# Performance work log

Hardware: AMD Instinct MI355X
Metric: run time of the kernel (lower is better)

## Reference

```python
"""Hybrid bidirectional encoder trunk: 2 layers with sandwich RMSNorm.

Layer 0 (even): one combined input projection D_MODEL -> 1536 columns split into
  mixer A (chunked gMLP spatial gating, 4 head groups x 128 ch, u/v halves) and
  mixer B (multi-scale centred mean pooling minus identity, 4 channel groups x 128 ch,
  windows 2/4/8/16), outputs concatenated (1024) -> one output projection.
Layer 1 (odd): mixer C, gated short convolution y = W_out(B * conv3(C * h)).
Every layer is followed by a dense SwiGLU FFN. Each sub-layer: x + RMSNorm_post(f(RMSNorm_pre(x))).

Inputs:  x_prompt (BATCH, SEQ, D_MODEL), x_sample (DEC_BATCH, DEC_SEQ, D_MODEL), weights.
Outputs: (y_prompt (BATCH, SEQ, D_MODEL), y_sample (DEC_BATCH, DEC_SEQ, D_MODEL)).
"""
import jax, jax.numpy as jnp
from jax import lax

D_MODEL = 1024
BATCH = 8
SEQ = 4096
DEPTH = 2
DEC_BATCH = 4
DEC_SEQ = 4096

CHUNK = 128
A_HEADS = 4
A_HEAD_DIM = 128
A_WIDTH = A_HEADS * A_HEAD_DIM
B_WINDOWS = (2, 4, 8, 16)
B_GROUPS = len(B_WINDOWS)
B_GROUP_DIM = 128
B_WIDTH = B_GROUPS * B_GROUP_DIM
AB_IN = 2 * A_WIDTH + B_WIDTH
AB_OUT = A_WIDTH + B_WIDTH
C_WIDTH = D_MODEL
CONV_W = 3
D_FF = -(-8 * D_MODEL // (3 * 256)) * 256
N_AB_LAYERS = (DEPTH + 1) // 2
N_C_LAYERS = DEPTH // 2
EPS = 1e-6


def rmsnorm(x, g):
    xf = x.astype(jnp.float32)
    y = xf * lax.rsqrt(jnp.mean(xf * xf, axis=-1, keepdims=True) + EPS)
    return (y * g.astype(jnp.float32)).astype(x.dtype)


def chunk_spatial_gate(u, v, g_v, w_s, b_s):
    bn, s, _ = v.shape
    n_c = s // CHUNK
    vf = v.reshape(bn, n_c, CHUNK, A_HEADS, A_HEAD_DIM).astype(jnp.float32)
    mu = jnp.mean(vf, axis=-1, keepdims=True)
    var = jnp.mean(jnp.square(vf - mu), axis=-1, keepdims=True)
    vn = ((vf - mu) * lax.rsqrt(var + EPS) * g_v.reshape(A_HEADS, A_HEAD_DIM).astype(jnp.float32)).astype(v.dtype)
    mixed = jnp.einsum('hpq,bcqhd->bcphd', w_s, vn) + jnp.transpose(b_s)[:, :, None]
    return u * mixed.reshape(bn, s, A_WIDTH)


def multiscale_pool(z, w_pool, pool_scale):
    s = z.shape[1]
    pos = jnp.arange(s)
    outs = []
    for gi, w in enumerate(B_WINDOWS):
        h = w // 2
        zg = z[..., gi * B_GROUP_DIM:(gi + 1) * B_GROUP_DIM].astype(jnp.float32)
        cs = jnp.cumsum(jnp.pad(zg, ((0, 0), (h + 1, h), (0, 0))), axis=1)
        win_sum = cs[:, w:w + s] - cs[:, 0:s]
        count = (jnp.minimum(pos + h, s) - jnp.maximum(pos - h, 0)).astype(jnp.float32)
        r = (win_sum / count[None, :, None] - zg).astype(z.dtype)
        outs.append(jnp.einsum('bsc,cd->bsd', r, w_pool[gi]))
    return jnp.concatenate(outs, axis=-1) * pool_scale


def mixer_ab(x, w_in, g_v, w_s, b_s, w_pool, pool_scale, w_out):
    hcomb = jnp.einsum('bsd,de->bse', x, w_in)
    u = jax.nn.gelu(hcomb[..., :A_WIDTH])
    v = jax.nn.gelu(hcomb[..., A_WIDTH:2 * A_WIDTH])
    z = hcomb[..., 2 * A_WIDTH:]
    a = chunk_spatial_gate(u, v, g_v, w_s, b_s)
    b = multiscale_pool(z, w_pool, pool_scale)
    return jnp.einsum('bse,ed->bsd', jnp.concatenate([a, b], axis=-1), w_out)


def mixer_c(x, w_in, conv_w, w_out):
    s = x.shape[1]
    hcomb = jnp.einsum('bsd,de->bse', x, w_in)
    gate_b = hcomb[..., :C_WIDTH]
    gate_c = hcomb[..., C_WIDTH:2 * C_WIDTH]
    hv = hcomb[..., 2 * C_WIDTH:]
    t = jnp.pad(gate_c * hv, ((0, 0), (1, 1), (0, 0)))
    conv = t[:, 0:s] * conv_w[0] + t[:, 1:s + 1] * conv_w[1] + t[:, 2:s + 2] * conv_w[2]
    return jnp.einsum('bse,ed->bsd', gate_b * conv, w_out)


def swiglu(x, w_gate, w_up, w_down):
    hg = jnp.einsum('bsd,df->bsf', x, w_gate)
    hu = jnp.einsum('bsd,df->bsf', x, w_up)
    return jnp.einsum('bsf,fd->bsd', jax.nn.silu(hg) * hu, w_down)


def trunk(x, norm_g, ab_w_in, ab_v_norm_g, ab_w_spatial, ab_b_spatial, ab_w_pool,
          ab_pool_scale, ab_w_out, c_w_in, c_conv_w, c_w_out, ffn_w_gate, ffn_w_up, ffn_w_down):
    for layer in range(DEPTH):
        g = norm_g[layer]
        h = rmsnorm(x, g[0])
        i = layer // 2
        if layer % 2 == 0:
            h = mixer_ab(h, ab_w_in[i], ab_v_norm_g[i], ab_w_spatial[i], ab_b_spatial[i],
                         ab_w_pool[i], ab_pool_scale[i], ab_w_out[i])
        else:
            h = mixer_c(h, c_w_in[i], c_conv_w[i], c_w_out[i])
        x = x + rmsnorm(h, g[1])
        h = swiglu(rmsnorm(x, g[2]), ffn_w_gate[layer], ffn_w_up[layer], ffn_w_down[layer])
        x = x + rmsnorm(h, g[3])
    return x


def setup_inputs(seed: int = 0) -> dict:
    key = jax.random.key(seed)
    ks = jax.random.split(key, 17)
    f32 = jnp.float32
    nrm = lambda k, shape, scale: jax.random.normal(k, shape, f32) * scale
    return {
        "x_prompt": jax.random.normal(ks[0], (BATCH, SEQ, D_MODEL), f32),
        "x_sample": jax.random.normal(ks[1], (DEC_BATCH, DEC_SEQ, D_MODEL), f32),
        "norm_g": 1.0 + nrm(ks[2], (DEPTH, 4, D_MODEL), 0.02),
        "ab_w_in": nrm(ks[3], (N_AB_LAYERS, D_MODEL, AB_IN), D_MODEL ** -0.5),
        "ab_v_norm_g": 1.0 + nrm(ks[4], (N_AB_LAYERS, A_WIDTH), 0.02),
        "ab_w_spatial": nrm(ks[5], (N_AB_LAYERS, A_HEADS, CHUNK, CHUNK), CHUNK ** -0.5),
        "ab_b_spatial": 1.0 + nrm(ks[6], (N_AB_LAYERS, A_HEADS, CHUNK), 0.02),
        "ab_w_pool": nrm(ks[7], (N_AB_LAYERS, B_GROUPS, B_GROUP_DIM, B_GROUP_DIM), B_GROUP_DIM ** -0.5),
        "ab_pool_scale": 1.0 + nrm(ks[8], (N_AB_LAYERS, B_WIDTH), 0.02),
        "ab_w_out": nrm(ks[9], (N_AB_LAYERS, AB_OUT, D_MODEL), AB_OUT ** -0.5),
        "c_w_in": nrm(ks[10], (N_C_LAYERS, D_MODEL, 3 * C_WIDTH), D_MODEL ** -0.5),
        "c_conv_w": nrm(ks[11], (N_C_LAYERS, CONV_W, C_WIDTH), CONV_W ** -0.5),
        "c_w_out": nrm(ks[12], (N_C_LAYERS, C_WIDTH, D_MODEL), C_WIDTH ** -0.5),
        "ffn_w_gate": nrm(ks[13], (DEPTH, D_MODEL, D_FF), D_MODEL ** -0.5),
        "ffn_w_up": nrm(ks[14], (DEPTH, D_MODEL, D_FF), D_MODEL ** -0.5),
        "ffn_w_down": nrm(ks[15], (DEPTH, D_FF, D_MODEL), D_FF ** -0.5),
    }


def reference(x_prompt, x_sample, norm_g, ab_w_in, ab_v_norm_g, ab_w_spatial, ab_b_spatial,
              ab_w_pool, ab_pool_scale, ab_w_out, c_w_in, c_conv_w, c_w_out,
              ffn_w_gate, ffn_w_up, ffn_w_down):
    y_prompt = trunk(x_prompt, norm_g, ab_w_in, ab_v_norm_g, ab_w_spatial, ab_b_spatial, ab_w_pool,
                     ab_pool_scale, ab_w_out, c_w_in, c_conv_w, c_w_out, ffn_w_gate, ffn_w_up, ffn_w_down)
    y_sample = trunk(x_sample, norm_g, ab_w_in, ab_v_norm_g, ab_w_spatial, ab_b_spatial, ab_w_pool,
                     ab_pool_scale, ab_w_out, c_w_in, c_conv_w, c_w_out, ffn_w_gate, ffn_w_up, ffn_w_down)
    return (y_prompt, y_sample)
```

## Files before the change

kernel.hip:

```cpp
#include <hip/hip_runtime.h>
#include <hip/hip_cooperative_groups.h>
#include <cstdio>
#include <cstdint>
namespace cg = cooperative_groups;

namespace pg8 {
#define PG8_LAS __attribute__((address_space(3)))
typedef unsigned short bf16_t;
typedef short bf16x8 __attribute__((ext_vector_type(8)));
typedef float f32x4 __attribute__((ext_vector_type(4)));
typedef unsigned u32x4 __attribute__((ext_vector_type(4)));
typedef unsigned u32x2 __attribute__((ext_vector_type(2)));
constexpr int BM = 256, BK = 64, HALF = 128, HTB = HALF * BK * 2  , STAGE_BYTES = 8 * HTB, NXCD = 8, WGM = 8;

__host__ __device__ __forceinline__ int lds_byte(int r, int c) { const int st = (r >> 4) * 2 + (c >> 5), rr = r & 15, cc = c & 31, ob = rr * 64 + cc * 2; return st * 1024 + (ob ^ (((ob >> 9) & 1) << 5)); }
__host__ __device__ __forceinline__ void stage_rc(int b, int& R, int& C) { const int st = b / 1024, sb = b % 1024, swz = sb ^ (((sb >> 9) & 1) << 5); R = (st >> 1) * 16 + swz / 64; C = (st & 1) * 32 + (swz % 64) / 2; }
__host__ __device__ __forceinline__ int perm32(int rho) { const int n = rho >> 4, i = rho & 15; return 8 * (i >> 2) + 4 * n + (i & 3); }

struct Unit { int pm, pn; };
struct Gemm { const bf16_t* A; const bf16_t* Bt; int M, N, K; };

struct StaticOrder {
    int nM, nN, nwg, G, c;
    __host__ __device__ void init(int M, int N, int G_, int c_) { nM = M / BM; nN = N / BM; nwg = nM * nN; G = G_; c = c_; }
    __host__ __device__ bool next(int i, Unit& u) const {
        const long L = (long)i * G + c; if (L >= nwg) return false;
        int wgid = (int)L; { const int q = nwg / NXCD, r = nwg % NXCD, xcd = wgid % NXCD, off = wgid / NXCD; wgid = (xcd < r ? xcd * (q + 1) : r * (q + 1) + (xcd - r) * q) + off; }
        const int nig = WGM * nN, gid = wgid / nig, fm = gid * WGM, gsz = (nM - fm) < WGM ? (nM - fm) : WGM;
        u.pm = fm + ((wgid % nig) % gsz); u.pn = (wgid % nig) / gsz; return true;
    }
    __device__ __forceinline__ void a_ready(const Unit&) const {}
    __device__ __forceinline__ void done(const Unit&) const {}
};

__device__ __forceinline__ unsigned cvt_pk_bf16(float lo, float hi) { unsigned r; asm volatile("v_cvt_pk_bf16_f32 %0, %1, %2" : "=v"(r) : "v"(lo), "v"(hi)); return r; }
__device__ __forceinline__ u32x4 pack8(const f32x4 v0, const f32x4 v1) { u32x4 w; w.x = cvt_pk_bf16(v0[0], v0[1]); w.y = cvt_pk_bf16(v0[2], v0[3]); w.z = cvt_pk_bf16(v1[0], v1[1]); w.w = cvt_pk_bf16(v1[2], v1[3]); return w; }
__device__ __forceinline__ float gelu_tanh(float x) { const float t = x * (1.0f + 0.044715f * x * x) * (-2.302208198f); return x * __builtin_amdgcn_rcpf(1.0f + __builtin_amdgcn_exp2f(t)); }
__device__ __forceinline__ float silu_f(float x) { return x * __builtin_amdgcn_rcpf(1.0f + __builtin_amdgcn_exp2f(x * (-1.4426950409f))); }
__device__ __forceinline__ f32x4 gelu4(const f32x4 v) { return (f32x4){gelu_tanh(v[0]), gelu_tanh(v[1]), gelu_tanh(v[2]), gelu_tanh(v[3])}; }
__device__ __forceinline__ f32x4 silu4(const f32x4 v) { return (f32x4){silu_f(v[0]), silu_f(v[1]), silu_f(v[2]), silu_f(v[3])}; }

struct EpiAct {
    static constexpr bool PERM = true, AFTER_DRAIN = false;
    bf16_t* O; int ldc; int n_act;
    __device__ __forceinline__ void operator()(const f32x4 (&acc)[2][2][4][2], const Unit& u, int wr, int wc, int fr, int fq) const {
        const int row0 = u.pm * BM + wr * 64 + fr, col0 = u.pn * BM + wc * 32 + 8 * fq; const bool act = u.pn < n_act;
#pragma unroll
        for (int ai = 0; ai < 2; ++ai)
#pragma unroll
            for (int m = 0; m < 4; ++m) { bf16_t* rowp = O + (size_t)(row0 + ai * HALF + m * 16) * ldc + col0;
#pragma unroll
                for (int bj = 0; bj < 2; ++bj) { f32x4 v0 = acc[ai][bj][m][0], v1 = acc[ai][bj][m][1];
                    if (act) { v0 = gelu4(v0); v1 = gelu4(v1); }
                    *(u32x4*)(rowp + bj * HALF) = pack8(v0, v1); } }
    }
};
struct EpiStats {
    static constexpr bool PERM = true, AFTER_DRAIN = false;
    bf16_t* O; float* part;
    __device__ __forceinline__ void operator()(const f32x4 (&acc)[2][2][4][2], const Unit& u, int wr, int wc, int fr, int fq) const {
        const int row0 = u.pm * BM + wr * 64 + fr, col0 = u.pn * BM + wc * 32 + 8 * fq;
#pragma unroll
        for (int ai = 0; ai < 2; ++ai)
#pragma unroll
            for (int m = 0; m < 4; ++m) { const int row = row0 + ai * HALF + m * 16; bf16_t* rowp = O + (size_t)row * 1024 + col0; float s = 0.f;
#pragma unroll
                for (int bj = 0; bj < 2; ++bj) { const f32x4 v0 = acc[ai][bj][m][0], v1 = acc[ai][bj][m][1];
                    s += (v0[0] * v0[0] + v0[1] * v0[1]) + (v0[2] * v0[2] + v0[3] * v0[3]) + (v1[0] * v1[0] + v1[1] * v1[1]) + (v1[2] * v1[2] + v1[3] * v1[3]);
                    *(u32x4*)(rowp + bj * HALF) = pack8(v0, v1); }
                s += __shfl_xor(s, 16); s += __shfl_xor(s, 32);
                if (fq == 0) part[(size_t)row * 16 + u.pn * 4 + wc] = s; }
    }
};
struct EpiSwiglu {
    static constexpr bool PERM = true, AFTER_DRAIN = false;
    bf16_t* O; int ldc;
    __device__ __forceinline__ void operator()(const f32x4 (&acc)[2][2][4][2], const Unit& u, int wr, int wc, int fr, int fq) const {
        const int row0 = u.pm * BM + wr * 64 + fr, col0 = u.pn * HALF + wc * 32 + 8 * fq;
#pragma unroll
        for (int ai = 0; ai < 2; ++ai)
#pragma unroll
            for (int m = 0; m < 4; ++m) { bf16_t* rowp = O + (size_t)(row0 + ai * HALF + m * 16) * ldc + col0;
                const f32x4 v0 = silu4(acc[ai][0][m][0]) * acc[ai][1][m][0], v1 = silu4(acc[ai][0][m][1]) * acc[ai][1][m][1];
                *(u32x4*)rowp = pack8(v0, v1); }
    }
};
struct EpiMulSplit {
    static constexpr bool PERM = true, AFTER_DRAIN = false;
    bf16_t* T; bf16_t* GB;
    __device__ __forceinline__ void operator()(const f32x4 (&acc)[2][2][4][2], const Unit& u, int wr, int wc, int fr, int fq) const {
        const int row0 = u.pm * BM + wr * 64 + fr;
        if (u.pn < 8) { const int col0 = u.pn * HALF + wc * 32 + 8 * fq;
#pragma unroll
            for (int ai = 0; ai < 2; ++ai)
#pragma unroll
                for (int m = 0; m < 4; ++m) { bf16_t* rowp = T + (size_t)(row0 + ai * HALF + m * 16) * 1024 + col0;
                    *(u32x4*)rowp = pack8(acc[ai][0][m][0] * acc[ai][1][m][0], acc[ai][0][m][1] * acc[ai][1][m][1]); }
        } else { const int col0 = (u.pn - 8) * BM + wc * 32 + 8 * fq;
#pragma unroll
            for (int ai = 0; ai < 2; ++ai)
#pragma unroll
                for (int m = 0; m < 4; ++m) { bf16_t* rowp = GB + (size_t)(row0 + ai * HALF + m * 16) * 1024 + col0;
#pragma unroll
                    for (int bj = 0; bj < 2; ++bj) *(u32x4*)(rowp + bj * HALF) = pack8(acc[ai][bj][m][0], acc[ai][bj][m][1]); }
        }
    }
};

template <class Epi, class Sched, bool ALIGN_EPI = false, bool SP2 = false>
__device__ __forceinline__ void gemm_phase(PG8_LAS unsigned char* lds, const Gemm g, const Sched& S, const Epi& E) {
    const int tid = threadIdx.x, wid = __builtin_amdgcn_readfirstlane(tid >> 6), lane = tid & 63, wr = wid >> 2, wc = wid & 3, fr = lane & 15, fq = lane >> 4;
    const int K = g.K, nt = K / BK;
    unsigned voffA[2], voffB[2];
#pragma unroll
    for (int i = 0; i < 2; ++i) { int R, C; stage_rc(tid * 16 + i * 8192, R, C); const int Rb = Epi::PERM ? ((R & ~31) + perm32(R & 31)) : R;
        voffA[i] = (unsigned)(R * K + C) * 2u; voffB[i] = (unsigned)(Rb * K + C) * 2u; }
    const size_t kstep = (size_t)(BK * 2);
    const size_t hstep = (size_t)HALF * K * 2;
    const size_t tstep = 2 * hstep;
    const unsigned ldsw = (unsigned)wid * 1024u;
    const int aoff = lds_byte(wr * 64 + fr, fq * 8), boff = lds_byte(wc * 32 + fr, fq * 8);
#define PG8_SA(b, h) (((b) * 2 + (h)) * HTB)
#define PG8_SB(b, h) ((4 + (b) * 2 + (h)) * HTB)
#define PG8_STAGE(bufoff, gbase, voff) do { _Pragma("unroll") for (int _i = 0; _i < 2; ++_i) \
        __builtin_amdgcn_global_load_lds((const unsigned*)((const char*)(gbase) + (voff)[_i]), (PG8_LAS unsigned*)(lds + (bufoff) + ldsw + _i * 8192), 16, 0, 0); } while (0)
#define PG8_LDA(dst, b, h) do { _Pragma("unroll") for (int m = 0; m < 4; ++m) _Pragma("unroll") for (int k = 0; k < 2; ++k) dst[m][k] = *(const PG8_LAS bf16x8*)(lds + PG8_SA(b, h) + aoff + m * 2048 + k * 1024); } while (0)
#define PG8_LDB(dst, b, h) do { _Pragma("unroll") for (int n = 0; n < 2; ++n) _Pragma("unroll") for (int k = 0; k < 2; ++k) dst[n][k] = *(const PG8_LAS bf16x8*)(lds + PG8_SB(b, h) + boff + n * 2048 + k * 1024); } while (0)
#define PG8_MMA(ai, bj, At, Bt) do { __builtin_amdgcn_s_setprio(1); _Pragma("unroll") for (int m = 0; m < 4; ++m) _Pragma("unroll") for (int n = 0; n < 2; ++n) _Pragma("unroll") for (int k = 0; k < 2; ++k) \
        acc[ai][bj][m][n] = __builtin_amdgcn_mfma_f32_16x16x32_bf16(Bt[n][k], At[m][k], acc[ai][bj][m][n], 0, 0, 0); __builtin_amdgcn_s_setprio(0); } while (0)
#define PG8_WAIT_V(n) asm volatile("s_waitcnt vmcnt(" #n ")" ::: "memory")
#define PG8_WAIT_L(n) asm volatile("s_waitcnt lgkmcnt(" #n ")" ::: "memory")
#define PG8_BAR __builtin_amdgcn_s_barrier()
#define PG8_SCHED __builtin_amdgcn_sched_barrier(0)
    Unit cur, nxt; int ui = 0;
    if (!S.next(0, cur)) return;
    f32x4 acc[2][2][4][2];
#pragma unroll
    for (int a = 0; a < 2; ++a)
#pragma unroll
        for (int b = 0; b < 2; ++b)
#pragma unroll
            for (int m = 0; m < 4; ++m)
#pragma unroll
                for (int n = 0; n < 2; ++n) acc[a][b][m][n] = (f32x4){0.f, 0.f, 0.f, 0.f};
    bf16x8 At[4][2], B0[2][2], B1[2][2];
    const char* cA = (const char*)g.A + (size_t)cur.pm * tstep; const char* cB = (const char*)g.Bt + (size_t)cur.pn * tstep;
    S.a_ready(cur);
    if constexpr (SP2) {
        PG8_STAGE(PG8_SB(0, 0), cB, voffB); PG8_STAGE(PG8_SB(0, 1), cB + hstep, voffB); PG8_STAGE(PG8_SA(0, 0), cA, voffA); PG8_STAGE(PG8_SA(0, 1), cA + hstep, voffA);
        if (wr == 1) PG8_BAR;
        PG8_WAIT_V(2); PG8_BAR;
        PG8_STAGE(PG8_SB(1, 0), cB + kstep, voffB); PG8_STAGE(PG8_SA(1, 0), cA + kstep, voffA); PG8_STAGE(PG8_SB(1, 1), cB + hstep + kstep, voffB);
        PG8_WAIT_V(6); PG8_BAR;
    } else {
        PG8_STAGE(PG8_SB(0, 0), cB, voffB); PG8_STAGE(PG8_SA(0, 0), cA, voffA); PG8_STAGE(PG8_SB(0, 1), cB + hstep, voffB); PG8_STAGE(PG8_SA(0, 1), cA + hstep, voffA);
        if (wr == 1) PG8_BAR;
        PG8_WAIT_V(4); PG8_BAR;
        PG8_STAGE(PG8_SB(1, 0), cB + kstep, voffB); PG8_STAGE(PG8_SA(1, 0), cA + kstep, voffA); PG8_STAGE(PG8_SB(1, 1), cB + hstep + kstep, voffB);
        PG8_WAIT_V(6); PG8_BAR;
    }
    for (;;) {
        const bool has_next = S.next(ui + 1, nxt);
        const char* nA = has_next ? (const char*)g.A + (size_t)nxt.pm * tstep : cA; const char* nB = has_next ? (const char*)g.Bt + (size_t)nxt.pn * tstep : cB;
        for (int t = 0; t < nt; t += 2) {
            const bool last = (t == nt - 2);
            const char* a1 = cA + (size_t)(t + 1) * kstep;
            const char* a2 = last ? nA : cA + (size_t)(t + 2) * kstep; const char* b2 = last ? nB : cB + (size_t)(t + 2) * kstep;
            const char* a3 = a2 + kstep; const char* b3 = b2 + kstep;
            if (last && has_next) S.a_ready(nxt);
            if constexpr (SP2) {
            PG8_LDB(B0, 0, 0); PG8_LDB(B1, 0, 1); PG8_SCHED; PG8_LDA(At, 0, 0); PG8_STAGE(PG8_SA(1, 1), a1 + hstep, voffA);
            PG8_WAIT_V(8); PG8_WAIT_L(0); PG8_BAR; PG8_MMA(0, 0, At, B0); PG8_MMA(0, 1, At, B1); PG8_BAR; PG8_SCHED;
            PG8_LDA(At, 0, 1); PG8_STAGE(PG8_SB(0, 0), b2, voffB); PG8_STAGE(PG8_SB(0, 1), b2 + hstep, voffB); PG8_STAGE(PG8_SA(0, 0), a2, voffA);
            PG8_WAIT_V(8); PG8_WAIT_L(0); PG8_BAR; PG8_MMA(1, 0, At, B0); PG8_MMA(1, 1, At, B1); PG8_BAR; PG8_SCHED;
            PG8_LDB(B0, 1, 0); PG8_LDB(B1, 1, 1); PG8_SCHED; PG8_LDA(At, 1, 0); PG8_STAGE(PG8_SA(0, 1), a2 + hstep, voffA);
            PG8_WAIT_V(8); PG8_WAIT_L(0); PG8_BAR; PG8_MMA(0, 0, At, B0); PG8_MMA(0, 1, At, B1); PG8_BAR; PG8_SCHED;
            PG8_LDA(At, 1, 1); PG8_STAGE(PG8_SB(1, 0), b3, voffB); PG8_STAGE(PG8_SB(1, 1), b3 + hstep, voffB); PG8_STAGE(PG8_SA(1, 0), a3, voffA);
            PG8_WAIT_V(8); PG8_WAIT_L(0); PG8_BAR; PG8_MMA(1, 0, At, B0); PG8_MMA(1, 1, At, B1); PG8_BAR; PG8_SCHED;
            } else {
            PG8_LDB(B0, 0, 0); PG8_SCHED; PG8_LDA(At, 0, 0); PG8_STAGE(PG8_SA(1, 1), a1 + hstep, voffA);
            PG8_WAIT_L(8); PG8_BAR; PG8_WAIT_L(0); PG8_MMA(0, 0, At, B0); PG8_BAR; PG8_SCHED;
            PG8_LDB(B1, 0, 1); PG8_STAGE(PG8_SB(0, 0), b2, voffB);
            PG8_BAR; PG8_WAIT_L(0); PG8_MMA(0, 1, At, B1); PG8_BAR;
            PG8_LDA(At, 0, 1); PG8_STAGE(PG8_SA(0, 0), a2, voffA);
            PG8_BAR; PG8_WAIT_L(0); PG8_MMA(1, 0, At, B0); PG8_BAR; PG8_SCHED;
            PG8_STAGE(PG8_SB(0, 1), b2 + hstep, voffB);
            PG8_WAIT_V(6); PG8_BAR; PG8_MMA(1, 1, At, B1); PG8_BAR;
            PG8_LDB(B0, 1, 0); PG8_SCHED; PG8_LDA(At, 1, 0); PG8_STAGE(PG8_SA(0, 1), a2 + hstep, voffA);
            PG8_WAIT_L(8); PG8_BAR; PG8_WAIT_L(0); PG8_MMA(0, 0, At, B0); PG8_BAR; PG8_SCHED;
            PG8_LDB(B1, 1, 1); PG8_STAGE(PG8_SB(1, 0), b3, voffB);
            PG8_BAR; PG8_WAIT_L(0); PG8_MMA(0, 1, At, B1); PG8_BAR;
            PG8_LDA(At, 1, 1); PG8_STAGE(PG8_SA(1, 0), a3, voffA);
            PG8_BAR; PG8_WAIT_L(0); PG8_MMA(1, 0, At, B0); PG8_BAR; PG8_SCHED;
            PG8_STAGE(PG8_SB(1, 1), b3 + hstep, voffB);
            PG8_WAIT_V(6); PG8_BAR; PG8_MMA(1, 1, At, B1); PG8_BAR;
            }
        }
        if constexpr (ALIGN_EPI) { if (wr == 0) PG8_BAR; }
        if constexpr (!Epi::AFTER_DRAIN) { E(acc, cur, wr, wc, fr, fq); S.done(cur); }
        if (!has_next) break;
#pragma unroll
        for (int a = 0; a < 2; ++a)
#pragma unroll
            for (int b = 0; b < 2; ++b)
#pragma unroll
                for (int m = 0; m < 4; ++m)
#pragma unroll
                    for (int n = 0; n < 2; ++n) acc[a][b][m][n] = (f32x4){0.f, 0.f, 0.f, 0.f};
        cur = nxt; cA = nA; cB = nB; ++ui;
        if constexpr (ALIGN_EPI) { if (wr == 1) PG8_BAR; }
    }
    PG8_WAIT_V(0);
    if constexpr (!ALIGN_EPI) { if (wr == 0) PG8_BAR; }
    PG8_BAR;
#undef PG8_SA
#undef PG8_SB
#undef PG8_STAGE
#undef PG8_LDA
#undef PG8_LDB
#undef PG8_MMA
#undef PG8_WAIT_V
#undef PG8_WAIT_L
#undef PG8_BAR
#undef PG8_SCHED
}
}

constexpr int D = 1024, SEQ = 4096, MP = 8 * SEQ, MS = 4 * SEQ, M = MP + MS;
constexpr int AB_IN = 1536, FF = 2816, CIN = 3072;
constexpr float EPS = 1e-6f;
constexpr int NWAVES = 8, NTHR = 512;

constexpr size_t MiB = 1u << 20;
constexpr size_t WS_WSB = 1 * MiB, WS_WPT = 1 * MiB + 128 * 1024;
constexpr size_t WS_W1 = 2 * MiB, WS_WO0 = 5 * MiB, WS_WGU0 = 7 * MiB, WS_WD0 = 18 * MiB, WS_WCI = 24 * MiB, WS_WCO = 30 * MiB, WS_WGU1 = 32 * MiB, WS_WD1 = 43 * MiB;
constexpr size_t WS_PART = 49 * MiB;
constexpr size_t WS_HF = 52 * MiB;
constexpr size_t WS_HC = WS_HF, WS_T = WS_HF, WS_GB = WS_HF + 96 * MiB;
constexpr size_t WS_HN = 316 * MiB;
constexpr size_t WS_MB = 412 * MiB;
constexpr size_t WS_END = 508 * MiB;
static_assert(WS_WD1 + (size_t)D * FF * 2 <= WS_PART && WS_PART + (size_t)M * 64 <= WS_HF && WS_HF + (size_t)M * FF * 2 <= WS_HN && WS_HN + (size_t)M * D * 2 <= WS_MB && WS_MB + (size_t)M * D * 2 <= WS_END, "d_ws map");
static_assert(WS_HC + (size_t)M * AB_IN * 2 <= WS_HN && WS_GB + (size_t)M * D * 2 <= WS_HN, "overlay map");

constexpr int LDS_BYTES = 147456;

#define LAS __attribute__((address_space(3)))
typedef unsigned short bf16;
typedef float f32x4 __attribute__((ext_vector_type(4)));
typedef unsigned u32x4 __attribute__((ext_vector_type(4)));
typedef unsigned u32x2 __attribute__((ext_vector_type(2)));
typedef short bf16x8 __attribute__((ext_vector_type(8)));
#define LDS_WAIT() asm volatile("s_waitcnt lgkmcnt(0)" ::: "memory")
__device__ __forceinline__ unsigned f2bf(float f) { unsigned u = __builtin_bit_cast(unsigned, f); return (u + 0x7fffu + ((u >> 16) & 1u)) >> 16; }
__device__ __forceinline__ unsigned pk2(float lo, float hi) { return f2bf(lo) | (f2bf(hi) << 16); }
__device__ __forceinline__ float bflo(unsigned u) { return __uint_as_float(u << 16); }
__device__ __forceinline__ float bfhi(unsigned u) { return __uint_as_float(u & 0xffff0000u); }
__device__ __forceinline__ float wave_sum(float v) {
#pragma unroll
    for (int o = 1; o < 64; o <<= 1) v += __shfl_xor(v, o);
    return v;
}

struct Frame {
    LAS unsigned char* lds;
    int tid, lane, wave, G;
    const float* in[16]; float* out; unsigned char* ws;
};

__device__ __forceinline__ int map_row(int mode, int n0) {
    if (mode == 0) return n0;
    if (mode == 1) return 256 * (n0 >> 7) + (n0 & 127);
    if (mode == 2) return 256 * (n0 >> 7) + 128 + (n0 & 127);
    if (n0 < 1024) return 2048 + n0;
    if (n0 < 2048) { const int j = n0 - 1024; return 256 * (j >> 7) + (j & 127); }
    { const int j = n0 - 2048; return 256 * (j >> 7) + 128 + (j & 127); }
}
__device__ __forceinline__ void p0_transpose_item(const float* W, int K, int N, bf16* WT, int mode, LAS float* scr, int item, int lane) {
    const int nblk = N / 32, kb = item / nblk, nb = item % nblk, k0 = 64 * kb, n0 = 32 * nb; const int drow0 = map_row(mode, n0);
#pragma unroll 8
    for (int i = 0; i < 32; ++i) { const int kk = 2 * i + (lane >> 5); scr[kk * 33 + (lane & 31)] = W[(size_t)(k0 + kk) * N + n0 + (lane & 31)]; }
    LDS_WAIT(); asm volatile("" ::: "memory");
    const int c = lane & 7;
#pragma unroll
    for (int j = 0; j < 4; ++j) { const int n = (lane >> 3) + 8 * j; const LAS float* s = scr + (8 * c) * 33 + n;
        u32x4 o; o.x = pk2(s[0 * 33], s[1 * 33]); o.y = pk2(s[2 * 33], s[3 * 33]); o.z = pk2(s[4 * 33], s[5 * 33]); o.w = pk2(s[6 * 33], s[7 * 33]);
        *(u32x4*)(WT + (size_t)(drow0 + n) * K + k0 + 8 * c) = o; }
    LDS_WAIT(); asm volatile("" ::: "memory");
}

template <int MODE>
__device__ __forceinline__ void norm_phase(const Frame& F, const float* gpost, const float* gpre) {
    const int lane = F.lane, c0 = 8 * lane; const int gw = blockIdx.x * NWAVES + F.wave, NGW = F.G * NWAVES;
    const bf16* MBp = (const bf16*)(F.ws + WS_MB); const float* part = (const float*)(F.ws + WS_PART); bf16* HN = (bf16*)(F.ws + WS_HN);
    f32x4 gp[4], gn[4];
#pragma unroll
    for (int j = 0; j < 4; ++j) { const int c = c0 + (j >> 1) * 512 + (j & 1) * 4;
        gp[j] = (MODE != 0) ? *(const f32x4*)(gpost + c) : (f32x4){0.f, 0.f, 0.f, 0.f};
        gn[j] = (MODE != 3) ? *(const f32x4*)(gpre + c) : (f32x4){0.f, 0.f, 0.f, 0.f}; }
    for (int row = gw; row < M; row += NGW) {
        const float* xr = (MODE <= 1) ? (row < MP ? F.in[0] + (size_t)row * D : F.in[1] + (size_t)(row - MP) * D) : F.out + (size_t)row * D;
        f32x4 x[4];
#pragma unroll
        for (int j = 0; j < 4; ++j) x[j] = *(const f32x4*)(xr + c0 + (j >> 1) * 512 + (j & 1) * 4);
        if (MODE != 0) {
            const bf16* mr = MBp + (size_t)row * D;
            const u32x4 m0 = *(const u32x4*)(mr + c0), m1 = *(const u32x4*)(mr + 512 + c0);
            const float ps = lane < 16 ? part[(size_t)row * 16 + lane] : 0.f;
            const float rstd = 1.0f / sqrtf(wave_sum(ps) * (1.0f / D) + EPS);
            x[0] += (f32x4){bflo(m0.x), bfhi(m0.x), bflo(m0.y), bfhi(m0.y)} * rstd * gp[0];
            x[1] += (f32x4){bflo(m0.z), bfhi(m0.z), bflo(m0.w), bfhi(m0.w)} * rstd * gp[1];
            x[2] += (f32x4){bflo(m1.x), bfhi(m1.x), bflo(m1.y), bfhi(m1.y)} * rstd * gp[2];
            x[3] += (f32x4){bflo(m1.z), bfhi(m1.z), bflo(m1.w), bfhi(m1.w)} * rstd * gp[3];
            float* orow = F.out + (size_t)row * D;
#pragma unroll
            for (int j = 0; j < 4; ++j) *(f32x4*)(orow + c0 + (j >> 1) * 512 + (j & 1) * 4) = x[j];
        }
        if (MODE != 3) {
            float s2 = 0.f;
#pragma unroll
            for (int j = 0; j < 4; ++j) s2 += (x[j][0] * x[j][0] + x[j][1] * x[j][1]) + (x[j][2] * x[j][2] + x[j][3] * x[j][3]);
            const float r2 = 1.0f / sqrtf(wave_sum(s2) * (1.0f / D) + EPS);
            bf16* hr = HN + (size_t)row * D;
#pragma unroll
            for (int h = 0; h < 2; ++h) { const f32x4 a = x[2 * h] * r2 * gn[2 * h], b = x[2 * h + 1] * r2 * gn[2 * h + 1];
                u32x4 o; o.x = pk2(a[0], a[1]); o.y = pk2(a[2], a[3]); o.z = pk2(b[0], b[1]); o.w = pk2(b[2], b[3]);
                *(u32x4*)(hr + c0 + h * 512) = o; }
        }
    }
}

__device__ __forceinline__ void p0_prologue(const Frame& F) {
    LAS float* scr = (LAS float*)(F.lds + F.wave * 16384);
    const int gw = blockIdx.x * NWAVES + F.wave, NGW = F.G * NWAVES;
    constexpr int I_W1 = 16 * 48, I_SQ = 16 * 32, I_GU = 16 * 88, I_DN = 44 * 32, I_CI = 16 * 96;
    constexpr int NITEMS = I_W1 + I_SQ + 2 * (2 * I_GU + I_DN) + I_CI + I_SQ;
    for (int it = gw; it < NITEMS; it += NGW) {
        int r = it; const float* W; int K, N, mode; size_t off;
        if (r < I_W1) { W = F.in[3]; K = D; N = AB_IN; mode = 0; off = WS_W1; }
        else if ((r -= I_W1) < I_SQ) { W = F.in[9]; K = D; N = D; mode = 0; off = WS_WO0; }
        else if ((r -= I_SQ) < I_GU) { W = F.in[13]; K = D; N = FF; mode = 1; off = WS_WGU0; }
        else if ((r -= I_GU) < I_GU) { W = F.in[14]; K = D; N = FF; mode = 2; off = WS_WGU0; }
        else if ((r -= I_GU) < I_DN) { W = F.in[15]; K = FF; N = D; mode = 0; off = WS_WD0; }
        else if ((r -= I_DN) < I_CI) { W = F.in[10]; K = D; N = CIN; mode = 3; off = WS_WCI; }
        else if ((r -= I_CI) < I_SQ) { W = F.in[12]; K = D; N = D; mode = 0; off = WS_WCO; }
        else if ((r -= I_SQ) < I_GU) { W = F.in[13] + (size_t)D * FF; K = D; N = FF; mode = 1; off = WS_WGU1; }
        else if ((r -= I_GU) < I_GU) { W = F.in[14] + (size_t)D * FF; K = D; N = FF; mode = 2; off = WS_WGU1; }
        else { r -= I_GU; W = F.in[15] + (size_t)D * FF; K = FF; N = D; mode = 0; off = WS_WD1; }
        p0_transpose_item(W, K, N, (bf16*)(F.ws + off), mode, scr, r, F.lane);
    }
    bf16* WSB = (bf16*)(F.ws + WS_WSB); bf16* WPT = (bf16*)(F.ws + WS_WPT);
    for (int i = blockIdx.x * NTHR + F.tid; i < 65536; i += F.G * NTHR) {
        WSB[i] = (bf16)f2bf(F.in[5][i]);
        const int g = i >> 14, d = (i >> 7) & 127, c = i & 127;
        WPT[i] = (bf16)f2bf(F.in[7][(g * 128 + c) * 128 + d]);
    }
    norm_phase<0>(F, nullptr, F.in[2]);
}

constexpr int MXS = 272;
__device__ __forceinline__ void mm128(const LAS unsigned char* X, const LAS unsigned char* Y, int w, int fr, int fq, f32x4 (&acc)[8]) {
#pragma unroll
    for (int db = 0; db < 8; ++db) acc[db] = (f32x4){0.f, 0.f, 0.f, 0.f};
#pragma unroll
    for (int ks = 0; ks < 4; ++ks) {
        const bf16x8 yb = *(const LAS bf16x8*)(Y + (16 * w + fr) * MXS + ks * 64 + fq * 16);
#pragma unroll
        for (int db = 0; db < 8; ++db) { const bf16x8 xa = *(const LAS bf16x8*)(X + (db * 16 + fr) * MXS + ks * 64 + fq * 16);
            acc[db] = __builtin_amdgcn_mfma_f32_16x16x32_bf16(xa, yb, acc[db], 0, 0, 0); }
    }
}
__device__ __forceinline__ void mixer_phase(const Frame& F) {
    LAS unsigned char* X = F.lds; LAS unsigned char* Y = F.lds + 128 * MXS; LAS unsigned char* Z = F.lds + 256 * MXS;
    const int tid = F.tid, lane = F.lane, w = F.wave, fr = lane & 15, fq = lane >> 4;
    const bf16* HC = (const bf16*)(F.ws + WS_HC); bf16* AB = (bf16*)(F.ws + WS_HN);
    const bf16* WSB = (const bf16*)(F.ws + WS_WSB); const bf16* WPT = (const bf16*)(F.ws + WS_WPT);
    const float* gv = F.in[4]; const float* bs = F.in[6]; const float* psc = F.in[8];
    for (int idx = blockIdx.x; idx < (M / 128) * 8; idx += F.G) {
        const int chunk = idx >> 3, sub = idx & 7, r0 = chunk * 128;
        if (sub < 4) {
            const int h = sub;
#pragma unroll
            for (int i = 0; i < 4; ++i) { const int pc = tid + i * NTHR, row = pc >> 4, c16 = pc & 15;
                *(LAS u32x4*)(Y + row * MXS + c16 * 16) = *(const u32x4*)(WSB + (h * 128 + row) * 128 + c16 * 8); }
            { const int row = tid >> 2, seg = tid & 3; const bf16* vp = HC + (size_t)(r0 + row) * AB_IN + 512 + h * 128 + seg * 32;
              float v[32];
#pragma unroll
              for (int i = 0; i < 4; ++i) { const u32x4 rw = *(const u32x4*)(vp + 8 * i);
                  v[8 * i + 0] = bflo(rw.x); v[8 * i + 1] = bfhi(rw.x); v[8 * i + 2] = bflo(rw.y); v[8 * i + 3] = bfhi(rw.y);
                  v[8 * i + 4] = bflo(rw.z); v[8 * i + 5] = bfhi(rw.z); v[8 * i + 6] = bflo(rw.w); v[8 * i + 7] = bfhi(rw.w); }
              float s = 0.f;
#pragma unroll
              for (int e = 0; e < 32; ++e) s += v[e];
              s += __shfl_xor(s, 1); s += __shfl_xor(s, 2); const float mu = s * (1.0f / 128.0f);
              float q = 0.f;
#pragma unroll
              for (int e = 0; e < 32; ++e) { v[e] -= mu; q += v[e] * v[e]; }
              q += __shfl_xor(q, 1); q += __shfl_xor(q, 2); const float rstd = 1.0f / sqrtf(q * (1.0f / 128.0f) + EPS);
              const float* gvp = gv + h * 128 + seg * 32;
#pragma unroll
              for (int e4 = 0; e4 < 8; ++e4) { const f32x4 g4 = *(const f32x4*)(gvp + 4 * e4);
#pragma unroll
                  for (int e = 0; e < 4; ++e) { const int d = seg * 32 + 4 * e4 + e;
                      *(LAS unsigned short*)(X + d * MXS + row * 2) = (unsigned short)f2bf(v[4 * e4 + e] * rstd * g4[e]); } }
            }
            __syncthreads();
            f32x4 acc[8]; mm128(X, Y, w, fr, fq, acc);
            const int p = 16 * w + fr; const float bias = bs[h * 128 + p];
            const bf16* up = HC + (size_t)(r0 + p) * AB_IN + h * 128 + fq * 4; bf16* op = AB + (size_t)(r0 + p) * D + h * 128 + fq * 4;
#pragma unroll
            for (int db = 0; db < 8; ++db) { const u32x2 uu = *(const u32x2*)(up + db * 16);
                u32x2 o; o.x = pk2(bflo(uu.x) * (acc[db][0] + bias), bfhi(uu.x) * (acc[db][1] + bias)); o.y = pk2(bflo(uu.y) * (acc[db][2] + bias), bfhi(uu.y) * (acc[db][3] + bias));
                *(u32x2*)(op + db * 16) = o; }
            __syncthreads();
        } else {
            const int gi = sub - 4, hh = 1 << gi; const int pos0 = r0 & (SEQ - 1);
#pragma unroll
            for (int i = 0; i < 4; ++i) { const int pc = tid + i * NTHR, row = pc >> 4, c16 = pc & 15;
                *(LAS u32x4*)(X + row * MXS + c16 * 16) = *(const u32x4*)(WPT + (gi * 128 + row) * 128 + c16 * 8); }
            for (int pc = tid; pc < 144 * 16; pc += NTHR) { const int zr = pc >> 4, c16 = pc & 15, pos = pos0 + zr - 8;
                u32x4 val = (u32x4){0u, 0u, 0u, 0u};
                if (pos >= 0 && pos < SEQ) val = *(const u32x4*)(HC + (size_t)(r0 + zr - 8) * AB_IN + 1024 + gi * 128 + c16 * 8);
                *(LAS u32x4*)(Z + zr * MXS + c16 * 16) = val; }
            __syncthreads();
            { const int i = tid >> 2, seg = tid & 3, pos = pos0 + i;
              const int hi = (pos + hh < SEQ) ? pos + hh : SEQ, lo = (pos - hh > 0) ? pos - hh : 0; const float inv = 1.0f / (float)(hi - lo);
#pragma unroll
              for (int gq = 0; gq < 4; ++gq) { const int cb = (seg * 32 + gq * 8) * 2;
                  float s[8];
#pragma unroll
                  for (int e = 0; e < 8; ++e) s[e] = 0.f;
                  for (int j = -hh; j < hh; ++j) { const u32x4 rw = *(const LAS u32x4*)(Z + (i + 8 + j) * MXS + cb);
                      s[0] += bflo(rw.x); s[1] += bfhi(rw.x); s[2] += bflo(rw.y); s[3] += bfhi(rw.y); s[4] += bflo(rw.z); s[5] += bfhi(rw.z); s[6] += bflo(rw.w); s[7] += bfhi(rw.w); }
                  const u32x4 zc = *(const LAS u32x4*)(Z + (i + 8) * MXS + cb);
                  u32x4 o; o.x = pk2(s[0] * inv - bflo(zc.x), s[1] * inv - bfhi(zc.x)); o.y = pk2(s[2] * inv - bflo(zc.y), s[3] * inv - bfhi(zc.y));
                  o.z = pk2(s[4] * inv - bflo(zc.z), s[5] * inv - bfhi(zc.z)); o.w = pk2(s[6] * inv - bflo(zc.w), s[7] * inv - bfhi(zc.w));
                  *(LAS u32x4*)(Y + i * MXS + cb) = o; }
            }
            __syncthreads();
            f32x4 acc[8]; mm128(X, Y, w, fr, fq, acc);
            const int i = 16 * w + fr; const float* pp = psc + gi * 128 + fq * 4; bf16* op = AB + (size_t)(r0 + i) * D + 512 + gi * 128 + fq * 4;
#pragma unroll
            for (int db = 0; db < 8; ++db) { const f32x4 sc = *(const f32x4*)(pp + db * 16); const f32x4 r = acc[db] * sc;
                u32x2 o; o.x = pk2(r[0], r[1]); o.y = pk2(r[2], r[3]); *(u32x2*)(op + db * 16) = o; }
            __syncthreads();
        }
    }
}

__device__ __forceinline__ void conv_phase(const Frame& F) {
    const bf16* T = (const bf16*)(F.ws + WS_T); const bf16* GB = (const bf16*)(F.ws + WS_GB); bf16* CV = (bf16*)(F.ws + WS_HN);
    const float* cw = F.in[11];
    for (int item = blockIdx.x * NTHR + F.tid; item < M * 128; item += F.G * NTHR) {
        const int row = item >> 7, c8 = (item & 127) * 8, pos = row & (SEQ - 1);
        const size_t o = (size_t)row * D + c8;
        const u32x4 z4 = (u32x4){0u, 0u, 0u, 0u};
        const u32x4 t1 = *(const u32x4*)(T + o), t0 = pos > 0 ? *(const u32x4*)(T + o - D) : z4, t2 = pos < SEQ - 1 ? *(const u32x4*)(T + o + D) : z4, gb = *(const u32x4*)(GB + o);
        const f32x4 w0a = *(const f32x4*)(cw + c8), w0b = *(const f32x4*)(cw + c8 + 4), w1a = *(const f32x4*)(cw + D + c8), w1b = *(const f32x4*)(cw + D + c8 + 4),
                    w2a = *(const f32x4*)(cw + 2 * D + c8), w2b = *(const f32x4*)(cw + 2 * D + c8 + 4);
        const f32x4 a0 = (f32x4){bflo(t0.x), bfhi(t0.x), bflo(t0.y), bfhi(t0.y)}, b0 = (f32x4){bflo(t0.z), bfhi(t0.z), bflo(t0.w), bfhi(t0.w)};
        const f32x4 a1 = (f32x4){bflo(t1.x), bfhi(t1.x), bflo(t1.y), bfhi(t1.y)}, b1 = (f32x4){bflo(t1.z), bfhi(t1.z), bflo(t1.w), bfhi(t1.w)};
        const f32x4 a2 = (f32x4){bflo(t2.x), bfhi(t2.x), bflo(t2.y), bfhi(t2.y)}, b2 = (f32x4){bflo(t2.z), bfhi(t2.z), bflo(t2.w), bfhi(t2.w)};
        const f32x4 ga = (f32x4){bflo(gb.x), bfhi(gb.x), bflo(gb.y), bfhi(gb.y)}, gbb = (f32x4){bflo(gb.z), bfhi(gb.z), bflo(gb.w), bfhi(gb.w)};
        const f32x4 ra = ga * (a0 * w0a + a1 * w1a + a2 * w2a), rb = gbb * (b0 * w0b + b1 * w1b + b2 * w2b);
        u32x4 ov; ov.x = pk2(ra[0], ra[1]); ov.y = pk2(ra[2], ra[3]); ov.z = pk2(rb[0], rb[1]); ov.w = pk2(rb[2], rb[3]);
        *(u32x4*)(CV + o) = ov;
    }
}

struct Args { const float* in[16]; float* out; unsigned char* ws; };
__global__ void __launch_bounds__(NTHR, 2) mk_fwd(Args args) {
    extern __shared__ __attribute__((aligned(16))) unsigned char lds_raw[];
    cg::grid_group grid = cg::this_grid();
    Frame F;
    F.lds = (LAS unsigned char*)lds_raw;
    F.tid = threadIdx.x; F.lane = F.tid & 63; F.wave = __builtin_amdgcn_readfirstlane(F.tid >> 6); F.G = gridDim.x;
#pragma unroll
    for (int i = 0; i < 16; ++i) F.in[i] = args.in[i];
    F.out = args.out; F.ws = args.ws;
    unsigned char* ws = args.ws;
    bf16* HN = (bf16*)(ws + WS_HN); bf16* MB = (bf16*)(ws + WS_MB); bf16* HF = (bf16*)(ws + WS_HF); float* PART = (float*)(ws + WS_PART);
    const float* ng = F.in[2];
    const int bid = (int)blockIdx.x;

    p0_prologue(F);
    grid.sync();
    { pg8::Gemm g{HN, (const bf16*)(ws + WS_W1), M, AB_IN, D}; pg8::StaticOrder S; S.init(M, AB_IN, F.G, bid);
      pg8::EpiAct E{(bf16*)(ws + WS_HC), AB_IN, 4};
      pg8::gemm_phase<pg8::EpiAct, pg8::StaticOrder, true, true>(F.lds, g, S, E); }
    grid.sync();
    mixer_phase(F);
    grid.sync();
    { pg8::Gemm g{HN, (const bf16*)(ws + WS_WO0), M, D, D}; pg8::StaticOrder S; S.init(M, D, F.G, bid);
      pg8::EpiStats E{MB, PART};
      pg8::gemm_phase<pg8::EpiStats, pg8::StaticOrder, true, true>(F.lds, g, S, E); }
    grid.sync();
    norm_phase<1>(F, ng + 1 * D, ng + 2 * D);
    grid.sync();
    { pg8::Gemm g{HN, (const bf16*)(ws + WS_WGU0), M, 2 * FF, D}; pg8::StaticOrder S; S.init(M, 2 * FF, F.G, bid);
      pg8::EpiSwiglu E{HF, FF};
      pg8::gemm_phase<pg8::EpiSwiglu, pg8::StaticOrder, true, true>(F.lds, g, S, E); }
    grid.sync();
    { pg8::Gemm g{HF, (const bf16*)(ws + WS_WD0), M, D, FF}; pg8::StaticOrder S; S.init(M, D, F.G, bid);
      pg8::EpiStats E{MB, PART};
      pg8::gemm_phase<pg8::EpiStats, pg8::StaticOrder, true, true>(F.lds, g, S, E); }
    grid.sync();
    norm_phase<2>(F, ng + 3 * D, ng + 4 * D);
    grid.sync();
    { pg8::Gemm g{HN, (const bf16*)(ws + WS_WCI), M, CIN, D}; pg8::StaticOrder S; S.init(M, CIN, F.G, bid);
      pg8::EpiMulSplit E{(bf16*)(ws + WS_T), (bf16*)(ws + WS_GB)};
      pg8::gemm_phase<pg8::EpiMulSplit, pg8::StaticOrder, true, true>(F.lds, g, S, E); }
    grid.sync();
    conv_phase(F);
    grid.sync();
    { pg8::Gemm g{HN, (const bf16*)(ws + WS_WCO), M, D, D}; pg8::StaticOrder S; S.init(M, D, F.G, bid);
      pg8::EpiStats E{MB, PART};
      pg8::gemm_phase<pg8::EpiStats, pg8::StaticOrder, true, true>(F.lds, g, S, E); }
    grid.sync();
    norm_phase<2>(F, ng + 5 * D, ng + 6 * D);
    grid.sync();
    { pg8::Gemm g{HN, (const bf16*)(ws + WS_WGU1), M, 2 * FF, D}; pg8::StaticOrder S; S.init(M, 2 * FF, F.G, bid);
      pg8::EpiSwiglu E{HF, FF};
      pg8::gemm_phase<pg8::EpiSwiglu, pg8::StaticOrder, true, true>(F.lds, g, S, E); }
    grid.sync();
    { pg8::Gemm g{HF, (const bf16*)(ws + WS_WD1), M, D, FF}; pg8::StaticOrder S; S.init(M, D, F.G, bid);
      pg8::EpiStats E{MB, PART};
      pg8::gemm_phase<pg8::EpiStats, pg8::StaticOrder, true, true>(F.lds, g, S, E); }
    grid.sync();
    norm_phase<3>(F, ng + 7 * D, nullptr);
}

extern "C" void kernel_launch(void* const* d_in, const int* in_sizes, int n_in, void* d_out, int out_size, void* d_ws, size_t ws_size, hipStream_t stream) {
    static int grid = 0;
    if (grid == 0) {
        if (n_in != 16 || out_size != M * D || ws_size < WS_END) { fprintf(stderr, "kernel_launch: unexpected shapes (n_in %d, out %d, ws %zu); nothing launched\n", n_in, out_size, ws_size); grid = -1; return; }
        int dev = 0, cus = 0, per_cu = 0;
        if (hipGetDevice(&dev) != hipSuccess || hipDeviceGetAttribute(&cus, hipDeviceAttributeMultiprocessorCount, dev) != hipSuccess) { grid = -1; return; }
        if (hipFuncSetAttribute((const void*)mk_fwd, hipFuncAttributeMaxDynamicSharedMemorySize, LDS_BYTES) != hipSuccess) { fprintf(stderr, "kernel_launch: hipFuncSetAttribute failed\n"); grid = -1; return; }
        if (hipOccupancyMaxActiveBlocksPerMultiprocessor(&per_cu, (const void*)mk_fwd, NTHR, LDS_BYTES) != hipSuccess || per_cu < 1) { fprintf(stderr, "kernel_launch: occupancy query says %d\n", per_cu); per_cu = 1; }
        (void)hipGetLastError();
        grid = cus;
    }
    if (grid < 0) return;
    Args a{};
    for (int i = 0; i < 16; ++i) a.in[i] = (const float*)d_in[i];
    a.out = (float*)d_out; a.ws = (unsigned char*)d_ws;
    void* kargs[] = {&a};
    hipError_t e = hipLaunchCooperativeKernel((const void*)mk_fwd, dim3(grid), dim3(NTHR), kargs, LDS_BYTES, stream);
    if (e != hipSuccess) fprintf(stderr, "kernel_launch: cooperative launch failed: %s (grid %d)\n", hipGetErrorString(e), grid);
}
```

Before: 2.966 ms.

## Replace cooperative grid.sync with hierarchical per-XCD atomic barrier

Swaps the cooperative-groups grid.sync between phases for a custom two-level barrier. Blocks first arrive on a per-XCD counter, and one leader per XCD then arrives on a top-level counter, with generation words released by the last arriver. The aim is to cut cross-die atomic contention and barrier latency across the 13 phase boundaries. In exchange it relies on workspace words at offset 0 being free, and adds spin timeouts plus an LDS scratch slot at the end of LDS that could clash with the GEMM staging buffers.

```diff
diff --git a/kernel.hip b/kernel.hip
--- a/kernel.hip
+++ b/kernel.hip
@@ -262,6 +262,68 @@
     return v;
 }
 
+
+#define XB_TMO      128
+#define XB_XCNT(j)  (256  + 64 * (j))
+#define XB_XSUB(j)  (1280 + 64 * (j))
+#define XB_XGEN(j)  (2304 + 64 * (j))
+#define XB_TOP      3328
+#define XB_TOPGEN   3392
+#define XCD_BAR_WORDS 3456
+#define XB_SPIN_CAP (1u << 18)
+__device__ __forceinline__ unsigned xb_ld(unsigned* p)              { return __hip_atomic_load(p, __ATOMIC_RELAXED, __HIP_MEMORY_SCOPE_AGENT); }
+__device__ __forceinline__ unsigned xb_add(unsigned* p, unsigned v) { return __hip_atomic_fetch_add(p, v, __ATOMIC_RELAXED, __HIP_MEMORY_SCOPE_AGENT); }
+__device__ __forceinline__ unsigned xb_xcc_id() { return (unsigned)__builtin_amdgcn_s_getreg((3 << 11) | 20) & 0xFu; }
+#define XB_SPIN(cond, bar) do { unsigned _sp = 0; while (cond) { __builtin_amdgcn_s_sleep(1); \
+    if ((++_sp & 255u) == 0u) { if (xb_ld(&(bar)[XB_TMO])) break; if (_sp > XB_SPIN_CAP) { atomicAdd(&(bar)[XB_TMO], 1u); break; } } } } while (0)
+struct XcdBarrier { unsigned* bar; unsigned x; volatile LAS unsigned* st; };
+__device__ __forceinline__ XcdBarrier xcd_barrier_post(unsigned* bar, volatile LAS unsigned* st) {
+    XcdBarrier b; b.bar = bar; b.x = xb_xcc_id(); b.st = st;
+    if (threadIdx.x == 0) (void)xb_add(&bar[XB_XCNT(b.x)], 1u);
+    return b;
+}
+__device__ __forceinline__ void xcd_barrier_complete(unsigned* bar, unsigned x, unsigned& nloc, unsigned& nx) {
+    const unsigned G = gridDim.x * gridDim.y * gridDim.z;
+    unsigned sum, cnt, mine, sp = 0u;
+    for (;;) {
+        sum = 0u; cnt = 0u; mine = 0u;
+#pragma unroll
+        for (unsigned j = 0; j < 16; ++j) { const unsigned c = xb_ld(&bar[XB_XCNT(j)]); sum += c; cnt += (c > 0u) ? 1u : 0u; mine = (j == x) ? c : mine; }
+        if (sum == G) break;
+        __builtin_amdgcn_s_sleep(1);
+        if ((++sp & 255u) == 0u) { if (xb_ld(&bar[XB_TMO])) break; if (sp > XB_SPIN_CAP) { atomicAdd(&bar[XB_TMO], 1u); break; } }
+    }
+    nloc = mine > 0u ? mine : 1u; nx = cnt > 0u ? cnt : 1u;
+}
+__device__ __forceinline__ void xcd_barrier(const XcdBarrier& b) {
+    asm volatile("s_waitcnt vmcnt(0)" ::: "memory");
+    __syncthreads();
+    if (threadIdx.x == 0) {
+        unsigned* bar = b.bar;
+        __builtin_amdgcn_s_waitcnt(0);
+        unsigned nloc = b.st[0], nx = b.st[1];
+        if (nloc == 0u) { xcd_barrier_complete(bar, b.x, nloc, nx); b.st[0] = nloc; b.st[1] = nx; }
+        const unsigned old = xb_add(&bar[XB_XSUB(b.x)], 1u);
+        const unsigned gen = old / nloc;
+        if (old + 1u == (gen + 1u) * nloc) {
+            __builtin_amdgcn_fence(__ATOMIC_RELEASE, "agent");
+            asm volatile("s_waitcnt vmcnt(0)" ::: "memory");
+            const unsigned og = xb_add(&bar[XB_TOP], 1u);
+            const unsigned tg = og / nx;
+            if (og + 1u == (tg + 1u) * nx) xb_add(&bar[XB_TOPGEN], 1u);
+            else XB_SPIN(xb_ld(&bar[XB_TOPGEN]) == tg, bar);
+            __builtin_amdgcn_fence(__ATOMIC_ACQUIRE, "agent");
+            xb_add(&bar[XB_XGEN(b.x)], 1u);
+            asm volatile("s_waitcnt vmcnt(0)" ::: "memory");
+        } else {
+            XB_SPIN(xb_ld(&bar[XB_XGEN(b.x)]) == gen, bar);
+            __builtin_amdgcn_fence(__ATOMIC_ACQUIRE, "agent");
+            asm volatile("s_waitcnt vmcnt(0)" ::: "memory");
+        }
+    }
+    __syncthreads();
+}
+
 struct Frame {
     LAS unsigned char* lds;
     int tid, lane, wave, G;
@@ -483,50 +545,56 @@
     const float* ng = F.in[2];
     const int bid = (int)blockIdx.x;
 
+    volatile LAS unsigned* bst = (volatile LAS unsigned*)(F.lds + LDS_BYTES - 64);
+    if (F.tid < 16) bst[F.tid] = 0u;
+    unsigned* barw = (unsigned*)ws;
+    if (bid == 0) for (int i = F.tid; i < XCD_BAR_WORDS; i += NTHR) __hip_atomic_store(barw + i, 0u, __ATOMIC_RELAXED, __HIP_MEMORY_SCOPE_AGENT);
     p0_prologue(F);
     grid.sync();
+    const XcdBarrier xbar = xcd_barrier_post(barw, bst);
+#define GRID_BAR() xcd_barrier(xbar)
     { pg8::Gemm g{HN, (const bf16*)(ws + WS_W1), M, AB_IN, D}; pg8::StaticOrder S; S.init(M, AB_IN, F.G, bid);
       pg8::EpiAct E{(bf16*)(ws + WS_HC), AB_IN, 4};
       pg8::gemm_phase<pg8::EpiAct, pg8::StaticOrder, true, true>(F.lds, g, S, E); }
-    grid.sync();
+    GRID_BAR();
     mixer_phase(F);
-    grid.sync();
+    GRID_BAR();
     { pg8::Gemm g{HN, (const bf16*)(ws + WS_WO0), M, D, D}; pg8::StaticOrder S; S.init(M, D, F.G, bid);
       pg8::EpiStats E{MB, PART};
       pg8::gemm_phase<pg8::EpiStats, pg8::StaticOrder, true, true>(F.lds, g, S, E); }
-    grid.sync();
+    GRID_BAR();
     norm_phase<1>(F, ng + 1 * D, ng + 2 * D);
-    grid.sync();
+    GRID_BAR();
     { pg8::Gemm g{HN, (const bf16*)(ws + WS_WGU0), M, 2 * FF, D}; pg8::StaticOrder S; S.init(M, 2 * FF, F.G, bid);
       pg8::EpiSwiglu E{HF, FF};
       pg8::gemm_phase<pg8::EpiSwiglu, pg8::StaticOrder, true, true>(F.lds, g, S, E); }
-    grid.sync();
+    GRID_BAR();
     { pg8::Gemm g{HF, (const bf16*)(ws + WS_WD0), M, D, FF}; pg8::StaticOrder S; S.init(M, D, F.G, bid);
       pg8::EpiStats E{MB, PART};
       pg8::gemm_phase<pg8::EpiStats, pg8::StaticOrder, true, true>(F.lds, g, S, E); }
-    grid.sync();
+    GRID_BAR();
     norm_phase<2>(F, ng + 3 * D, ng + 4 * D);
-    grid.sync();
+    GRID_BAR();
     { pg8::Gemm g{HN, (const bf16*)(ws + WS_WCI), M, CIN, D}; pg8::StaticOrder S; S.init(M, CIN, F.G, bid);
       pg8::EpiMulSplit E{(bf16*)(ws + WS_T), (bf16*)(ws + WS_GB)};
       pg8::gemm_phase<pg8::EpiMulSplit, pg8::StaticOrder, true, true>(F.lds, g, S, E); }
-    grid.sync();
+    GRID_BAR();
     conv_phase(F);
-    grid.sync();
+    GRID_BAR();
     { pg8::Gemm g{HN, (const bf16*)(ws + WS_WCO), M, D, D}; pg8::StaticOrder S; S.init(M, D, F.G, bid);
       pg8::EpiStats E{MB, PART};
       pg8::gemm_phase<pg8::EpiStats, pg8::StaticOrder, true, true>(F.lds, g, S, E); }
-    grid.sync();
+    GRID_BAR();
     norm_phase<2>(F, ng + 5 * D, ng + 6 * D);
-    grid.sync();
+    GRID_BAR();
     { pg8::Gemm g{HN, (const bf16*)(ws + WS_WGU1), M, 2 * FF, D}; pg8::StaticOrder S; S.init(M, 2 * FF, F.G, bid);
       pg8::EpiSwiglu E{HF, FF};
       pg8::gemm_phase<pg8::EpiSwiglu, pg8::StaticOrder, true, true>(F.lds, g, S, E); }
-    grid.sync();
+    GRID_BAR();
     { pg8::Gemm g{HF, (const bf16*)(ws + WS_WD1), M, D, FF}; pg8::StaticOrder S; S.init(M, D, F.G, bid);
       pg8::EpiStats E{MB, PART};
       pg8::gemm_phase<pg8::EpiStats, pg8::StaticOrder, true, true>(F.lds, g, S, E); }
-    grid.sync();
+    GRID_BAR();
     norm_phase<3>(F, ng + 7 * D, nullptr);
 }
 
```

After: 2.670 ms. -10.0%, faster.
